# Optimization experiments

Measured on AMD Instinct MI355X. Metric: run time of the kernel, lower is better.

## Reference

```python
"""Hybrid decoder layer: macaron SwiGLU pair around parallel head groups
(forgetting attention + gated linear attention) with sandwich RMSNorm and
gated per-layer input embeddings.

Inputs:  x (BATCH, SEQ, D_MODEL) float32, p (DEPTH, BATCH, SEQ, 256) float32,
         per-layer weights stacked on a leading DEPTH axis.
Output:  (BATCH, SEQ, D_MODEL).
"""
import jax, jax.numpy as jnp
from jax import lax
import numpy as np

D_MODEL = 4096
BATCH = 1
SEQ = 8192
DEPTH = 1

PLE_DIM = 256
D_FF = 11008
EPS = 1e-6
MACARON_WEIGHT = 0.5
FOX_HEAD_DIM = 128
FOX_WIDTH = D_MODEL // 2
FOX_HEADS = FOX_WIDTH // FOX_HEAD_DIM
Q_BLOCK = 128
GLA_WIDTH = D_MODEL - FOX_WIDTH
GLA_HEADS = 4
GLA_HEAD_V = GLA_WIDTH // GLA_HEADS
GLA_KEY_WIDTH = GLA_WIDTH // 2
GLA_HEAD_K = GLA_KEY_WIDTH // GLA_HEADS
GLA_GATE_RANK = 16
GLA_TAU = 16.0
GLA_CHUNK = 64
IN_SPLIT_SIZES = (FOX_WIDTH, FOX_WIDTH, FOX_WIDTH, FOX_HEADS,
                  GLA_KEY_WIDTH, GLA_KEY_WIDTH, GLA_WIDTH, GLA_WIDTH, GLA_GATE_RANK)
W_IN_COLS = 3 * FOX_WIDTH + FOX_HEADS + 2 * GLA_KEY_WIDTH + 2 * GLA_WIDTH + GLA_GATE_RANK


def rms_norm(x, g):
    xf = x.astype(jnp.float32)
    y = xf * lax.rsqrt(jnp.mean(xf * xf, axis=-1, keepdims=True) + EPS)
    return (y * g.astype(jnp.float32)).astype(x.dtype)


def swiglu(x, w_gate, w_up, w_down):
    return (jax.nn.silu(x @ w_gate) * (x @ w_up)) @ w_down


def forgetting_attention(q, k, v, log_f):
    """Causal softmax attention with logit bias sum_{s<j<=t} log f_j.
    q,k,v: (B,S,H,dh); log_f: (B,S,H) float32. Returns (B,S,H,dh)."""
    B, S, H, dh = q.shape
    n_blk = S // Q_BLOCK
    scale = dh ** -0.5
    qf = jnp.transpose(q, (0, 2, 1, 3)).astype(jnp.float32) * scale
    kf = jnp.transpose(k, (0, 2, 1, 3)).astype(jnp.float32)
    vf = jnp.transpose(v, (0, 2, 1, 3)).astype(jnp.float32)
    c = jnp.transpose(jnp.cumsum(log_f, axis=1), (0, 2, 1))
    k_pos = jnp.arange(S)

    def block(i):
        start = i * Q_BLOCK
        qb = lax.dynamic_slice_in_dim(qf, start, Q_BLOCK, axis=2)
        cb = lax.dynamic_slice_in_dim(c, start, Q_BLOCK, axis=2)
        s = jnp.einsum('bhqd,bhkd->bhqk', qb, kf) + cb[..., :, None] - c[:, :, None, :]
        q_pos = start + jnp.arange(Q_BLOCK)
        s = jnp.where(k_pos[None, :] <= q_pos[:, None], s, -jnp.inf)
        pr = jax.nn.softmax(s, axis=-1)
        return jnp.einsum('bhqk,bhkd->bhqd', pr, vf)

    o = lax.map(block, jnp.arange(n_blk))
    o = jnp.transpose(o, (1, 0, 3, 2, 4)).reshape(B, S, H, dh)
    return o.astype(q.dtype)


def gla_chunked(q, k, v, log_a):
    """Gated linear attention S_t = diag(a_t) S_{t-1} + k_t^T v_t, o_t = q_t S_t,
    evaluated chunk-wise. q,k,log_a: (B,S,H,dk); v: (B,S,H,dv). Returns float32 (B,S,H,dv)."""
    B, S, H, dk = q.shape
    dv = v.shape[-1]
    C = GLA_CHUNK
    n = S // C

    def chunks(t):
        return jnp.transpose(t.astype(jnp.float32).reshape(B, n, C, H, t.shape[-1]), (0, 3, 1, 2, 4))

    qc = chunks(q) * (dk ** -0.5)
    kc = chunks(k)
    vc = chunks(v)
    b = jnp.cumsum(chunks(log_a), axis=3)
    b_last = b[:, :, :, -1:, :]
    q_dec = qc * jnp.exp(b)
    k_inv = kc * jnp.exp(-b)
    k_to_end = kc * jnp.exp(b_last - b)
    causal = jnp.tril(jnp.ones((C, C), dtype=bool))
    A = jnp.where(causal, jnp.einsum('bhnqd,bhnkd->bhnqk', q_dec, k_inv), 0.0)
    o_intra = jnp.einsum('bhnqk,bhnke->bhnqe', A, vc)

    def step(state, inp):
        qd, kd, vv, dl = inp
        o = jnp.einsum('bhcd,bhde->bhce', qd, state)
        state = jnp.exp(dl)[..., None] * state + jnp.einsum('bhcd,bhce->bhde', kd, vv)
        return state, o

    xs = (jnp.transpose(q_dec, (2, 0, 1, 3, 4)),
          jnp.transpose(k_to_end, (2, 0, 1, 3, 4)),
          jnp.transpose(vc, (2, 0, 1, 3, 4)),
          jnp.transpose(b_last[:, :, :, 0, :], (2, 0, 1, 3)))
    state0 = jnp.zeros((B, H, dk, dv), jnp.float32)
    _, o_inter = lax.scan(step, state0, xs)
    o = o_intra + jnp.transpose(o_inter, (1, 2, 0, 3, 4))
    return jnp.transpose(o, (0, 2, 3, 1, 4)).reshape(B, S, H, dv)


def _w(key, shape, fan_in):
    return jax.random.normal(key, shape, jnp.float32) * (fan_in ** -0.5)


def _g(key, shape):
    return 1.0 + 0.02 * jax.random.normal(key, shape, jnp.float32)


def setup_inputs(seed: int = 0) -> dict:
    key = jax.random.key(seed)
    ks = jax.random.split(key, 23)
    L = DEPTH
    return {
        "x": jax.random.normal(ks[0], (BATCH, SEQ, D_MODEL), jnp.float32),
        "p": jax.random.normal(ks[1], (DEPTH, BATCH, SEQ, PLE_DIM), jnp.float32),
        "ffn1_norm_pre": _g(ks[2], (L, D_MODEL)),
        "ffn1_w_gate": _w(ks[3], (L, D_MODEL, D_FF), D_MODEL),
        "ffn1_w_up": _w(ks[4], (L, D_MODEL, D_FF), D_MODEL),
        "ffn1_w_down": _w(ks[5], (L, D_FF, D_MODEL), D_FF),
        "ffn1_norm_post": _g(ks[6], (L, D_MODEL)),
        "mix_norm_pre": _g(ks[7], (L, D_MODEL)),
        "w_in": _w(ks[8], (L, D_MODEL, W_IN_COLS), D_MODEL),
        "fox_b_f": 0.1 * jax.random.normal(ks[9], (L, FOX_HEADS), jnp.float32),
        "gla_w_gate": _w(ks[10], (L, GLA_GATE_RANK, GLA_KEY_WIDTH), GLA_GATE_RANK),
        "gla_b_gate": 0.1 * jax.random.normal(ks[11], (L, GLA_KEY_WIDTH), jnp.float32),
        "gla_norm_g": _g(ks[12], (L, GLA_HEAD_V)),
        "w_o": _w(ks[13], (L, D_MODEL, D_MODEL), D_MODEL),
        "mix_norm_post": _g(ks[14], (L, D_MODEL)),
        "ffn2_norm_pre": _g(ks[15], (L, D_MODEL)),
        "ffn2_w_gate": _w(ks[16], (L, D_MODEL, D_FF), D_MODEL),
        "ffn2_w_up": _w(ks[17], (L, D_MODEL, D_FF), D_MODEL),
        "ffn2_w_down": _w(ks[18], (L, D_FF, D_MODEL), D_FF),
        "ffn2_norm_post": _g(ks[19], (L, D_MODEL)),
        "ple_w_proj": _w(ks[20], (L, PLE_DIM, D_MODEL), PLE_DIM),
        "ple_norm": _g(ks[21], (L, D_MODEL)),
        "ple_w_gate": _w(ks[22], (L, D_MODEL, D_MODEL), D_MODEL),
    }


def reference(x, p, ffn1_norm_pre, ffn1_w_gate, ffn1_w_up, ffn1_w_down, ffn1_norm_post,
              mix_norm_pre, w_in, fox_b_f, gla_w_gate, gla_b_gate, gla_norm_g, w_o, mix_norm_post,
              ffn2_norm_pre, ffn2_w_gate, ffn2_w_up, ffn2_w_down, ffn2_norm_post,
              ple_w_proj, ple_norm, ple_w_gate):
    B, S, _ = x.shape
    offsets = np.cumsum(IN_SPLIT_SIZES)[:-1].tolist()
    h = x
    for i in range(DEPTH):
        f1 = swiglu(rms_norm(h, ffn1_norm_pre[i]), ffn1_w_gate[i], ffn1_w_up[i], ffn1_w_down[i])
        h = h + MACARON_WEIGHT * rms_norm(f1, ffn1_norm_post[i])

        a = rms_norm(h, mix_norm_pre[i])
        proj = a @ w_in[i]
        fq, fk, fv, ff, gq, gk, gv, gr, glr = jnp.split(proj, offsets, axis=-1)

        log_f = jax.nn.log_sigmoid((ff + fox_b_f[i]).astype(jnp.float32))
        o_fox = forgetting_attention(fq.reshape(B, S, FOX_HEADS, FOX_HEAD_DIM),
                                     fk.reshape(B, S, FOX_HEADS, FOX_HEAD_DIM),
                                     fv.reshape(B, S, FOX_HEADS, FOX_HEAD_DIM), log_f)

        log_a = jax.nn.log_sigmoid((glr @ gla_w_gate[i] + gla_b_gate[i]).astype(jnp.float32)) / GLA_TAU
        o_gla = gla_chunked(gq.reshape(B, S, GLA_HEADS, GLA_HEAD_K),
                            gk.reshape(B, S, GLA_HEADS, GLA_HEAD_K),
                            gv.reshape(B, S, GLA_HEADS, GLA_HEAD_V),
                            log_a.reshape(B, S, GLA_HEADS, GLA_HEAD_K))
        o_gla = rms_norm(o_gla, gla_norm_g[i]).astype(h.dtype) * jax.nn.silu(gr).reshape(B, S, GLA_HEADS, GLA_HEAD_V)

        mixed = jnp.concatenate([o_fox.reshape(B, S, FOX_WIDTH).astype(h.dtype),
                                 o_gla.reshape(B, S, GLA_WIDTH)], axis=-1)
        h = h + rms_norm(mixed @ w_o[i], mix_norm_post[i])

        f2 = swiglu(rms_norm(h, ffn2_norm_pre[i]), ffn2_w_gate[i], ffn2_w_up[i], ffn2_w_down[i])
        h = h + MACARON_WEIGHT * rms_norm(f2, ffn2_norm_post[i])

        e = rms_norm(p[i] @ ple_w_proj[i], ple_norm[i])
        h = h + e * jax.nn.sigmoid(h @ ple_w_gate[i])
    return h
```

## Files before the change

### kernel.hip

```cpp
#include <hip/hip_runtime.h>
#include <cstdio>
#include <cstdint>
namespace pg8 {
#define PG8_LAS __attribute__((address_space(3)))
typedef unsigned short bf16_t;
typedef short bf16x8 __attribute__((ext_vector_type(8)));
typedef float f32x4 __attribute__((ext_vector_type(4)));
typedef unsigned u32x4 __attribute__((ext_vector_type(4)));
constexpr int BM = 256, BK = 64, HALF = 128, HTB = HALF * BK * 2  , STAGE_BYTES = 8 * HTB, NXCD = 8, WGM = 8;

__host__ __device__ __forceinline__ int lds_byte(int r, int c) { const int st = (r >> 4) * 2 + (c >> 5), rr = r & 15, cc = c & 31, ob = rr * 64 + cc * 2; return st * 1024 + (ob ^ (((ob >> 9) & 1) << 5)); }
__host__ __device__ __forceinline__ void stage_rc(int b, int& R, int& C) { const int st = b / 1024, sb = b % 1024, swz = sb ^ (((sb >> 9) & 1) << 5); R = (st >> 1) * 16 + swz / 64; C = (st & 1) * 32 + (swz % 64) / 2; }
__host__ __device__ __forceinline__ int perm32(int rho) { const int n = rho >> 4, i = rho & 15; return 8 * (i >> 2) + 4 * n + (i & 3); }

struct Unit { int pm, pn; };
struct Gemm { const bf16_t* A; const bf16_t* Bt; int M, N, K; };

struct StaticOrder {
    int nM, nN, nwg, G, c;
    __host__ __device__ void init(int M, int N, int G_, int c_) { nM = M / BM; nN = N / BM; nwg = nM * nN; G = G_; c = c_; }
    __host__ __device__ bool next(int i, Unit& u) const {
        const long L = (long)i * G + c; if (L >= nwg) return false;
        int wgid = (int)L; { const int q = nwg / NXCD, r = nwg % NXCD, xcd = wgid % NXCD, off = wgid / NXCD; wgid = (xcd < r ? xcd * (q + 1) : r * (q + 1) + (xcd - r) * q) + off; }
        const int nig = WGM * nN, gid = wgid / nig, fm = gid * WGM, gsz = (nM - fm) < WGM ? (nM - fm) : WGM;
// ... 303 lines not shown

__device__ __forceinline__ XcdBarrier xcd_barrier_post(unsigned* bar, volatile LAS unsigned* st) {
    XcdBarrier b; b.bar = bar; b.x = xb_xcc_id(); b.st = st;
    if (threadIdx.x == 0) (void)xb_add(&bar[XB_XCNT(b.x)], 1u);
    return b;
}
__device__ __forceinline__ void xcd_barrier_complete(unsigned* bar, unsigned x, unsigned& nloc, unsigned& nx) {
    const unsigned G = gridDim.x * gridDim.y * gridDim.z;
    unsigned sum, cnt, mine, sp = 0u;
    for (;;) {
        sum = 0u; cnt = 0u; mine = 0u;
#pragma unroll
        for (unsigned j = 0; j < 16; ++j) { const unsigned c = xb_ld(&bar[XB_XCNT(j)]); sum += c; cnt += (c > 0u) ? 1u : 0u; mine = (j == x) ? c : mine; }
        if (sum == G) break;
        __builtin_amdgcn_s_sleep(1);
        if ((++sp & 255u) == 0u) { if (xb_ld(&bar[XB_TMO])) break; if (sp > XB_SPIN_CAP) { atomicAdd(&bar[XB_TMO], 1u); break; } }
    }
    nloc = mine > 0u ? mine : 1u; nx = cnt > 0u ? cnt : 1u;
}

__device__ __forceinline__ void xcd_barrier(const XcdBarrier& b) {
    asm volatile("s_waitcnt vmcnt(0)" ::: "memory");
    __syncthreads();
    if (threadIdx.x == 0) {
        unsigned* bar = b.bar;
        __builtin_amdgcn_s_waitcnt(0);
        unsigned nloc = b.st[0], nx = b.st[1];
        if (nloc == 0u) { xcd_barrier_complete(bar, b.x, nloc, nx); b.st[0] = nloc; b.st[1] = nx; }
        const unsigned old = xb_add(&bar[XB_XSUB(b.x)], 1u);
        const unsigned gen = old / nloc;
        if (old + 1u == (gen + 1u) * nloc) {
            __builtin_amdgcn_fence(__ATOMIC_RELEASE, "agent");
            asm volatile("s_waitcnt vmcnt(0)" ::: "memory");
            const unsigned og = xb_add(&bar[XB_TOP], 1u);
            const unsigned tg = og / nx;
            if (og + 1u == (tg + 1u) * nx) xb_add(&bar[XB_TOPGEN], 1u);
            else XB_SPIN(xb_ld(&bar[XB_TOPGEN]) == tg, bar);
            __builtin_amdgcn_fence(__ATOMIC_ACQUIRE, "agent");
            xb_add(&bar[XB_XGEN(b.x)], 1u);
            asm volatile("s_waitcnt vmcnt(0)" ::: "memory");
        } else {
            XB_SPIN(xb_ld(&bar[XB_XGEN(b.x)]) == gen, bar);
            __builtin_amdgcn_fence(__ATOMIC_ACQUIRE, "agent");
            asm volatile("s_waitcnt vmcnt(0)" ::: "memory");
        }
    }
    __syncthreads();
}


struct Frame {
    LAS unsigned char* lds;
    volatile LAS unsigned* MISC;
    gu32* ctl;
    int tid, lane, wave;
    int vcu, G;
};
__device__ __forceinline__ float wave_sum(float v) {
#pragma unroll
    for (int o = 1; o < 64; o <<= 1) v += __shfl_xor(v, o);
    return v;
}
template <class RowMap>
__device__ __forceinline__ void p0_transpose_item(const float* W, int N, int K, LAS float* scr, int kb, int nb, int lane, const RowMap& rm) {
    const int k0 = 64 * kb, n0 = 32 * nb;
#pragma unroll 8
    for (int i = 0; i < 32; ++i) { const int kk = 2 * i + (lane >> 5); scr[kk * 33 + (lane & 31)] = W[(size_t)(k0 + kk) * N + n0 + (lane & 31)]; }
    LDS_WAIT(); asm volatile("" ::: "memory");
    const int c = lane & 7;
#pragma unroll
    for (int j = 0; j < 4; ++j) { const int n = (lane >> 3) + 8 * j; const LAS float* s = scr + (8 * c) * 33 + n;
        v4u o; o.x = pk2(s[0 * 33], s[1 * 33]); o.y = pk2(s[2 * 33], s[3 * 33]); o.z = pk2(s[4 * 33], s[5 * 33]); o.w = pk2(s[6 * 33], s[7 * 33]);
        *(GAS v4u*)(rm(n0 + n) + k0 + 8 * c) = o; }
    LDS_WAIT(); asm volatile("" ::: "memory");
}
struct RmPlain { bf16* WT; int K; __device__ __forceinline__ bf16* operator()(int n) const { return WT + (size_t)n * K; } };
struct RmGateUp { bf16* WT; int up; __device__ __forceinline__ bf16* operator()(int n) const { return WT + (size_t)(256 * (n >> 7) + 128 * up + (n & 127)) * DM; } };
struct RmWin { bf16* WT; bf16* SK;
    __device__ __forceinline__ bf16* operator()(int n) const {
        if (n < 6144) return WT + (size_t)n * DM;
        if (n < 6160) return SK + (size_t)(n - 6144) * DM;
        if (n < 12304) return WT + (size_t)(n - 16) * DM;
        return SK + (size_t)(16 + n - 12304) * DM; } };

__device__ __forceinline__ void norm_row_to_bf16(const float* xrow, const float* g, bf16* orow, int lane) {
    const GAS f32x4* xr = (const GAS f32x4*)xrow + lane; const GAS f32x4* gr = (const GAS f32x4*)g + lane;
    f32x4 v[16]; float s = 0.f;
#pragma unroll
    for (int j = 0; j < 16; ++j) { v[j] = xr[64 * j]; s += (v[j].x * v[j].x + v[j].y * v[j].y) + (v[j].z * v[j].z + v[j].w * v[j].w); }
    const float rstd = 1.f / sqrtf(wave_sum(s) * (1.f / DM) + EPS);
    GAS v2u* o8 = (GAS v2u*)orow + lane;
#pragma unroll
    for (int j = 0; j < 16; ++j) { const f32x4 gg = gr[64 * j]; v2u w; w.x = pk2(v[j].x * rstd * gg.x, v[j].y * rstd * gg.y); w.y = pk2(v[j].z * rstd * gg.z, v[j].w * rstd * gg.w); o8[64 * j] = w; }
}
template <bool NORM2>
__device__ __forceinline__ void resid_row(const float* frow, const float* baserow, float wgt, const float* g1, const float* g2, float* hout, bf16* bout, int lane) {
    const GAS f32x4* fr = (const GAS f32x4*)frow + lane; const GAS f32x4* br = (const GAS f32x4*)baserow + lane;
    const GAS f32x4* g1r = (const GAS f32x4*)g1 + lane; const GAS f32x4* g2r = (const GAS f32x4*)g2 + lane;
    f32x4 v[16]; float s = 0.f;
#pragma unroll
    for (int j = 0; j < 16; ++j) { v[j] = fr[64 * j]; s += (v[j].x * v[j].x + v[j].y * v[j].y) + (v[j].z * v[j].z + v[j].w * v[j].w); }
    const float rw = wgt / sqrtf(wave_sum(s) * (1.f / DM) + EPS);
    float s2 = 0.f; GAS f32x4* ho = (GAS f32x4*)hout + lane;
#pragma unroll
    for (int j = 0; j < 16; ++j) { const f32x4 b = br[64 * j], gg = g1r[64 * j]; v[j] = b + v[j] * rw * gg; ho[64 * j] = v[j];
        s2 += (v[j].x * v[j].x + v[j].y * v[j].y) + (v[j].z * v[j].z + v[j].w * v[j].w);
        if ((j & 3) == 3) asm volatile("" ::: "memory"); }
    GAS v2u* o8 = (GAS v2u*)bout + lane;
    if (NORM2) { const float r2 = 1.f / sqrtf(wave_sum(s2) * (1.f / DM) + EPS);
#pragma unroll
        for (int j = 0; j < 16; ++j) { const f32x4 gg = g2r[64 * j]; v2u w; w.x = pk2(v[j].x * r2 * gg.x, v[j].y * r2 * gg.y); w.y = pk2(v[j].z * r2 * gg.z, v[j].w * r2 * gg.w); o8[64 * j] = w;
            if ((j & 7) == 7) asm volatile("" ::: "memory"); } }
    else {
#pragma unroll
        for (int j = 0; j < 16; ++j) { v2u w; w.x = pk2(v[j].x, v[j].y); w.y = pk2(v[j].z, v[j].w); o8[64 * j] = w; } }
}

__device__ __forceinline__ void skinny_gemm(Frame& F, const bf16* XN, const bf16* WSK, float* FFGLR) {
    LAS float* red = (LAS float*)(F.lds + RING_OFF);
    const int r = F.lane & 31, h = F.lane >> 5;
    for (int blk = F.vcu; blk < S / 32; blk += F.G) {
        const bf16* ap = XN + (size_t)(blk * 32 + r) * DM + F.wave * 512 + 8 * h; const bf16* bp = WSK + (size_t)r * DM + F.wave * 512 + 8 * h;
        f32x16 acc = {};
#pragma unroll 8
        for (int ks = 0; ks < 32; ++ks) { const bf16x8 a = *(const GAS bf16x8*)(ap + ks * 16), b = *(const GAS bf16x8*)(bp + ks * 16);
            acc = __builtin_amdgcn_mfma_f32_32x32x16_bf16(a, b, acc, 0, 0, 0); }
        __syncthreads();
#pragma unroll
        for (int i = 0; i < 16; ++i) red[(F.wave * 32 + ((i & 3) + 8 * (i >> 2) + 4 * h)) * 33 + r] = acc[i];
        __syncthreads();
        for (int e = F.tid; e < 1024; e += NWAVES * 64) { const int row = e >> 5, col = e & 31; float s = 0.f;
#pragma unroll
            for (int w = 0; w < 8; ++w) s += red[(w * 32 + row) * 33 + col];
            FFGLR[(size_t)(blk * 32 + row) * 32 + col] = s; }
    }
    __syncthreads();
}


__device__ __forceinline__ void fox_norms(Frame& F, const bf16* Q, const bf16* K, gu32* NRM) {
    const int gw_ = F.vcu * NWAVES + F.wave, ngw = F.G * NWAVES, sub = F.lane >> 4, l16 = F.lane & 15;
    for (int hd = 0; hd < FH; ++hd) { float mq = 0.f, mk = 0.f;
        for (int r0 = gw_ * 4; r0 < S; r0 += ngw * 4) { const size_t o = ((size_t)hd * S + r0 + sub) * FD + l16 * 8;
            const v4u a = *(const GAS v4u*)(Q + o), b = *(const GAS v4u*)(K + o);
            float sq = bflo(a.x) * bflo(a.x) + bfhi(a.x) * bfhi(a.x) + bflo(a.y) * bflo(a.y) + bfhi(a.y) * bfhi(a.y) + bflo(a.z) * bflo(a.z) + bfhi(a.z) * bfhi(a.z) + bflo(a.w) * bflo(a.w) + bfhi(a.w) * bfhi(a.w);
            float sk = bflo(b.x) * bflo(b.x) + bfhi(b.x) * bfhi(b.x) + bflo(b.y) * bflo(b.y) + bfhi(b.y) * bfhi(b.y) + bflo(b.z) * bflo(b.z) + bfhi(b.z) * bfhi(b.z) + bflo(b.w) * bflo(b.w) + bfhi(b.w) * bfhi(b.w);
#pragma unroll
            for (int o2 = 1; o2 < 16; o2 <<= 1) { sq += __shfl_xor(sq, o2); sk += __shfl_xor(sk, o2); }
            mq = fmaxf(mq, sq); mk = fmaxf(mk, sk); }
        mq = fmaxf(mq, __shfl_xor(mq, 16)); mq = fmaxf(mq, __shfl_xor(mq, 32)); mk = fmaxf(mk, __shfl_xor(mk, 16)); mk = fmaxf(mk, __shfl_xor(mk, 32));
        if (F.lane == 0) { __hip_atomic_fetch_max(NRM + 2 * hd, __builtin_bit_cast(unsigned, mq), RLX_AGENT); __hip_atomic_fetch_max(NRM + 2 * hd + 1, __builtin_bit_cast(unsigned, mk), RLX_AGENT); } }
}
constexpr float CF_SCALE = SIMPLE_ATTN ? 1.0f : 11.313708498984761f;
__device__ __forceinline__ void fox_prep(Frame& F, const float* FFGLR, const float* bfv, float* cf) {
    LAS float* sc = (LAS float*)(F.lds + RING_OFF);
    for (int hd = F.vcu; hd < FH; hd += F.G) {
        const float b = bfv[hd]; const int t0 = F.tid * 16; float v[16]; float run = 0.f;
#pragma unroll
        for (int j = 0; j < 16; ++j) { run += log_sigmoid_f(FFGLR[(size_t)(t0 + j) * 32 + hd] + b); v[j] = run; }
        float inc = run;
#pragma unroll
        for (int o = 1; o < 64; o <<= 1) { const float n = __shfl_up(inc, o); if (F.lane >= o) inc += n; }
        __syncthreads();
        if (F.lane == 63) sc[512 + F.wave] = inc;
        __syncthreads();
        float woff = 0.f;
// ... 257 lines not shown
    SWRITE_HV(0); SBAR();
    if (NT > 1) { SLOAD_H(Kh, Vh, Ch, KBASE(1)); CLOAD(Ch, KBASE(1), 1); }
    SBAR(); qkt<0>(pA0, pA1, K_lds, CK_lds, r32, hi, Qw, cq);
    MASKT(pA0, pA1, 0); partialSM(pA0, pA1, m_reg, mnA, alA);
    if (NT > 1) { VMW(); SWRITE_H(1); }
    __syncthreads();
#define HALF_STEP(PX0, PX1, mnX, alX, PY0, PY1, alY, t, KB, VB, SB) do {                                                      \
        SBAR(); qkt<KB>(PX0, PX1, K_lds, CK_lds, r32, hi, Qw, cq);                                             \
        finishSM(PY0, PY1, alY, l_reg, pa0, pa1, pa2, pa3); SBAR();                                                           \
        if ((t) + 1 < NT) { SLOAD_H(Kh, Vh, Ch, KBASE((t) + 1)); CLOAD(Ch, KBASE((t) + 1), SB); SBAR(); }                                               \
        pv_tile<VB>(o, vb0, pa0, pa1, pa2, pa3); MASKT(PX0, PX1, (t)); partialSM(PX0, PX1, m_reg, mnX, alX);                                        \
        __syncthreads();                                                                                                      \
        if ((t) + 1 < NT) { VMW(); SWRITE_H(SB); }                                                                          \
        RESC(alX); __syncthreads(); } while (0)
    for (int t = 1; t + 1 < NT; t += 2) {
        HALF_STEP(pB0, pB1, mnB, alB, pA0, pA1, alA, t, 1, 0, 0);
        HALF_STEP(pA0, pA1, mnA, alA, pB0, pB1, alB, t + 1, 0, 1, 1);
    }
    const bool even = (NT & 1) == 0;
    if (even) { SBAR(); qkt<1>(pB0, pB1, K_lds, CK_lds, r32, hi, Qw, cq); SBAR(); }
    { const bf16* nK = B.K + (size_t)nxt.hd * SEQ * D; const bf16* nV = B.V + (size_t)nxt.hd * SEQ * D; const float* nC = B.C + (size_t)nxt.hd * SEQ;
      SLOAD_H(nK, nV, nC, kbn); CLOAD(nC, kbn, 0); } SBAR();
    finishSM(pA0, pA1, alA, l_reg, pa0, pa1, pa2, pa3); SBAR();
    pv_tile<0>(o, vb0, pa0, pa1, pa2, pa3);
    if (even) { MASKT(pB0, pB1, NT - 1); partialSM(pB0, pB1, m_reg, mnB, alB); __syncthreads(); RESC(alB);
        finishSM(pB0, pB1, alB, l_reg, pa0, pa1, pa2, pa3); SBAR(); pv_tile<1>(o, vb0, pa0, pa1, pa2, pa3); }
    SBAR();
    bf16x8 qt[8];
#pragma unroll
    for (int d0 = 0; d0 < 8; ++d0) qt[d0] = ld8(B.Q + (size_t)nxt.hd * SEQ * D + (size_t)(nxt.P0 + wid * QBLK + r32) * D + d0 * 16 + hi * 8);
    S.cq = (B.C + (size_t)nxt.hd * SEQ)[nxt.P0 + wid * QBLK + r32];
    SBAR(); SEAM_K0();
    if (hi == 0) li_l[r32] = l_reg; asm volatile("s_waitcnt lgkmcnt(0)" ::: "memory");
    float rli[16];
#pragma unroll
    for (int r = 0; r < 16; ++r) rli[r] = __builtin_amdgcn_rcpf(li_l[crow(r, hi)]);
    bf16* Ow = B.O + cur.hd * D + (size_t)(cur.P0 + wid * QBLK) * LDO;
#pragma unroll
    for (int r = 0; r < 16; ++r) { const int orow = crow(r, hi);
#pragma unroll
        for (int d0 = 0; d0 < 4; ++d0) { const float v = o[d0][r] * rli[r];
            const float vn = __shfl_xor(v, 1);
            if ((r32 & 1) == 0) *(unsigned*)(Ow + (size_t)orow * LDO + d0 * 32 + r32) = cvtpk(v, vn); } }
    SBAR();
#pragma unroll
    for (int d0 = 0; d0 < 8; ++d0) *(bf16x8*)(Qw + KSWZ(r32, ((d0 & 3) * 16 + hi * 8) * 2) + (d0 >> 2) * 128) = qt[d0];
    __syncthreads();
#undef RESC
#undef KBASE
#undef MASKT
#undef SEAM_K0
#undef HALF_STEP
}
#undef ROW
#undef VMW
#undef VMWN
#undef SLOAD_H
#undef CLOAD
#undef SWRITE_HK
#undef SWRITE_HV
#undef SWRITE_H
#undef KSWZ
#undef SBAR
}
#endif

#if !SIMPLE_ATTN
__device__ __forceinline__ int fox_jlo(const float* CS, const gu32* NRM, int hd, int P0, int lane) {
    const float qm2 = __builtin_bit_cast(float, __hip_atomic_load(NRM + 2 * hd, RLX_AGENT)), km2 = __builtin_bit_cast(float, __hip_atomic_load(NRM + 2 * hd + 1, RLX_AGENT));
    const float braw = 30.0f * 11.313708498984761f + 2.0f * sqrtf(qm2 * km2) * 1.0001f + 1.0f;
    const float* c = CS + (size_t)hd * S; const float c0 = c[P0]; const int jd = P0 >> 6;
    const int j0 = lane, j1 = lane + 64;
    const bool p0 = j0 <= jd && (c0 - c[64 * (j0 <= jd ? j0 : jd) + 63] > -braw), p1 = j1 <= jd && (c0 - c[64 * (j1 <= jd ? j1 : jd) + 63] > -braw);
    const unsigned long long b0 = __ballot(p0), b1 = __ballot(p1);
    int jl = b0 ? __builtin_ctzll(b0) : (b1 ? 64 + __builtin_ctzll(b1) : jd);
    return __builtin_amdgcn_readfirstlane(jl < jd ? jl : jd);
}
__device__ __forceinline__ fa::BlockRef fox_ref(int item, int pass, int jl0, int jl1) {
    const int y = item & 15, qb = pass ? 31 - y : y; fa::BlockRef r; r.hd = (item >> 4) & 15; r.P0 = qb * fa::QB; r.jlo = pass ? jl1 : jl0;
    return r;
}
__device__ __forceinline__ void fox_phase(Frame& F, char* lds, const bf16* Q, const bf16* K, const bf16* V, const float* CS, const gu32* NRM, bf16* MIX) {
    constexpr int NITEMS = FH * 16 * (PROBE_REPEAT == 61 ? 2 : 1);
    int item = F.vcu; if (item >= NITEMS) return;
    int pass = 0;
    const fa::Bases B{Q, K, V, CS, MIX};
    int jl0 = fox_jlo(CS, NRM, (item >> 4) & 15, (item & 15) * fa::QB, F.lane), jl1 = fox_jlo(CS, NRM, (item >> 4) & 15, (31 - (item & 15)) * fa::QB, F.lane);
    fa::BlockRef cur = fox_ref(item, 0, jl0, jl1);
    fa::Seam Sm;
    fa::fox_prime(B, cur, lds, Sm);
    for (;;) {
        const bool more_pass = pass == 0, more_item = item + F.G < NITEMS, last = !more_pass && !more_item;
        int itn = item, passn = pass + 1;
        if (!more_pass) { passn = 0; itn = more_item ? item + F.G : item;
            if (more_item) { jl0 = fox_jlo(CS, NRM, (itn >> 4) & 15, (itn & 15) * fa::QB, F.lane); jl1 = fox_jlo(CS, NRM, (itn >> 4) & 15, (31 - (itn & 15)) * fa::QB, F.lane); } }
        const fa::BlockRef nxt = last ? cur : fox_ref(itn, passn, jl0, jl1);
        fa::fox_block(B, cur, nxt, lds, Sm);
        if (last) break;
        cur = nxt; item = itn; pass = passn;
    }
}
#endif

#if !SIMPLE_GLA
constexpr int GP_GLR = 0, GP_TOT = 4096, GP_QD = 6144, GP_KI = GP_QD + 64 * 528, GP_KET = GP_KI + 64 * 528, GP_AS = GP_KET + 256 * 144, GP_END = GP_AS + 64 * 144;
static_assert(GP_END <= 131072, "gla prep LDS");
__device__ __forceinline__ void gla_prep(Frame& F, const bf16* GQ, const bf16* GK, const bf16* GV, const float* FFGLR, const float* Wg, const float* bg,
                                         bf16* QDF, bf16* KEF, bf16* AMF, bf16* VTF, float* DL) {
    LAS float* glr = (LAS float*)(F.lds + GP_GLR); LAS float* tot = (LAS float*)(F.lds + GP_TOT);
    LAS unsigned char* QD = F.lds + GP_QD; LAS unsigned char* KI = F.lds + GP_KI; LAS unsigned char* KET = F.lds + GP_KET; LAS unsigned char* AS = F.lds + GP_AS;
    const int tid = F.tid, lane = F.lane, r = lane & 31, hh = lane >> 5;
    for (int job = F.vcu; job < NCH * GH; job += F.G) {
        const int n = job >> 2, h = job & 3, t0 = n * GC;
        __syncthreads();
        for (int e = tid; e < 1024; e += NWAVES * 64) glr[e] = FFGLR[(size_t)(t0 + (e >> 4)) * 32 + 16 + (e & 15)];
        {
            const int c = tid, slice = c >> 5, cr = c & 31; const bf16* vp = GV + (size_t)t0 * GVW + h * GDV + c;
            bf16* vo = VTF + ((size_t)((n * 4 + h) * 16 + slice) * 4) * 512 + cr * 8;
#pragma unroll
            for (int ks = 0; ks < 4; ++ks)
#pragma unroll
                for (int half = 0; half < 2; ++half) { unsigned short e[8];
#pragma unroll
                    for (int j = 0; j < 8; ++j) e[j] = vp[(size_t)(16 * ks + 8 * half + j) * GVW];
                    v4u o; o.x = e[0] | ((unsigned)e[1] << 16); o.y = e[2] | ((unsigned)e[3] << 16); o.z = e[4] | ((unsigned)e[5] << 16); o.w = e[6] | ((unsigned)e[7] << 16);
                    *(GAS v4u*)(vo + ks * 512 + half * 256) = o; }
        }
        __syncthreads();
        const int d = tid & 255, th = tid >> 8, col = h * GDK + d;
        float bcum[32];
        {   float wg[16];
#pragma unroll
            for (int q = 0; q < 16; ++q) wg[q] = Wg[q * GKW + col];
            const float bgv = bg[col]; float run = 0.f;
#pragma unroll
            for (int i = 0; i < 32; ++i) { const int t = th * 32 + i; float z = bgv;
#pragma unroll
                for (int q = 0; q < 16; ++q) z += glr[t * 16 + q] * wg[q];
                run += log_sigmoid_f(z) * 0.0625f; bcum[i] = run; }
            tot[th * 256 + d] = run; }
        __syncthreads();
        const float tot0 = tot[d], blast = tot0 + tot[256 + d], boff = th ? tot0 : 0.f;
        if (th == 1) DL[(size_t)(n * 4 + h) * 256 + d] = __expf(blast);
        {   const bf16* qp = GQ + (size_t)(t0 + th * 32) * GKW + col; const bf16* kp = GK + (size_t)(t0 + th * 32) * GKW + col;
            unsigned kew[4];
#pragma unroll
            for (int i = 0; i < 32; ++i) { const int t = th * 32 + i; const float bb = bcum[i] + boff, qv = bf2f(qp[(size_t)i * GKW]), kv = bf2f(kp[(size_t)i * GKW]);
                const float eb = __expf(bb), qd = qv * 0.0625f * eb, ki = kv * __expf(-bb), ke = kv * __expf(blast - bb);
                *(LAS unsigned short*)(QD + t * 528 + d * 2) = (unsigned short)f2bf(qd);
                *(LAS unsigned short*)(KI + t * 528 + d * 2) = (unsigned short)f2bf(ki);
                const unsigned kb = f2bf(ke);
                if (i & 1) kew[(i >> 1) & 3] |= kb << 16; else kew[(i >> 1) & 3] = kb;
                if ((i & 7) == 7) { v4u o; o.x = kew[0]; o.y = kew[1]; o.z = kew[2]; o.w = kew[3]; *(LAS v4u*)(KET + d * 144 + (t - 7) * 2) = o; } }
        }
        __syncthreads();
        {
            const int r16 = lane & 15, g = lane >> 4;
#pragma unroll
            for (int tt = 0; tt < 2; ++tt) { const int T = 2 * F.wave + tt, mti = T >> 2, nti = T & 3;
                f32x4 acc = {0.f, 0.f, 0.f, 0.f};
#pragma unroll
                for (int ks = 0; ks < 8; ++ks) { const bf16x8 a = *(const LAS bf16x8*)(QD + (mti * 16 + r16) * 528 + (ks * 32 + 8 * g) * 2), b = *(const LAS bf16x8*)(KI + (nti * 16 + r16) * 528 + (ks * 32 + 8 * g) * 2);
                    acc = __builtin_amdgcn_mfma_f32_16x16x32_bf16(a, b, acc, 0, 0, 0); }
#pragma unroll
                for (int i = 0; i < 4; ++i) { const int tq = mti * 16 + 4 * g + i, tk = nti * 16 + r16;
                    *(LAS unsigned short*)(AS + tq * 144 + tk * 2) = (unsigned short)f2bf(tk <= tq ? acc[i] : 0.f); } }
        }
        __syncthreads();
        {   const size_t jb = (size_t)(n * 4 + h);
            { const int f = tid >> 6, mt = f >> 2, ks = f & 3;
              *(GAS v4u*)(AMF + (jb * 8 + f) * 512 + lane * 8) = *(const LAS v4u*)(AS + (32 * mt + r) * 144 + (16 * ks + 8 * hh) * 2); }
#pragma unroll
            for (int i = 0; i < 4; ++i) { const int f = (tid >> 6) + 8 * i;
                { const int w = f >> 2, mt = (f >> 1) & 1, s = f & 1; const LAS unsigned char* src = QD + (32 * mt + r) * 528 + (32 * w + 16 * s + 4 * hh) * 2;
                  const v2u lo = *(const LAS v2u*)src, hi = *(const LAS v2u*)(src + 16); v4u o; o.x = lo.x; o.y = lo.y; o.z = hi.x; o.w = hi.y;
                  *(GAS v4u*)(QDF + (jb * 32 + f) * 512 + lane * 8) = o; }
                { const int w = f >> 2, ks = f & 3;
// ... 10 lines not shown
    return __builtin_bit_cast(bf16x8, p);
}
__device__ __forceinline__ void gla_scan(Frame& F, const bf16* QDF, const bf16* KEF, const bf16* AMF, const bf16* VTF, const float* DL, float* OGLA) {
    LAS float* P = (LAS float*)(F.lds + RING_OFF);
    const int tid = F.tid, lane = F.lane, w = F.wave, r = lane & 31, hh = lane >> 5;
    for (int job = F.vcu; job < GH * 16; job += F.G) {
        const int h = job >> 4, sl = job & 15;
        const GAS char* qb = (const GAS char*)QDF + ((size_t)h * 32 + w * 4) * 1024;
        const GAS char* kb = (const GAS char*)KEF + ((size_t)h * 32 + w * 4) * 1024;
        const GAS char* ab = (const GAS char*)AMF + ((size_t)h * 8 + (w & 1) * 4 + (w >> 1)) * 1024;
        const GAS char* vb = (const GAS char*)VTF + (((size_t)h * 16 + sl) * 4) * 1024;
        const GAS char* db = (const GAS char*)DL + (h * 256 + 32 * w) * 4;
        GAS char* ob = (GAS char*)OGLA + ((size_t)h * GDV + sl * 32) * 4;
        unsigned lo16 = lane * 16, lod = hh * 16, loo = ((tid >> 5) * 4 * GVW + (tid & 31)) * 4;
        asm volatile("" : "+v"(lo16), "+v"(lod), "+v"(loo));
        f32x16 St = {};
        GlaSet A, B;
#define GLA_LOAD(X, n_) do { const size_t n__ = (size_t)(n_); \
            const GAS char* q__ = qb + n__ * 131072; const GAS char* k__ = kb + n__ * 131072; const GAS char* v__ = vb + n__ * 262144; const GAS char* d__ = db + n__ * 4096; \
            _Pragma("unroll") for (int i_ = 0; i_ < 4; ++i_) { X.qd[i_] = *(const GAS bf16x8*)(q__ + i_ * 1024 + lo16); X.ke[i_] = *(const GAS bf16x8*)(k__ + i_ * 1024 + lo16); \
                X.vt[i_] = *(const GAS bf16x8*)(v__ + i_ * 1024 + lo16); X.dl[i_] = *(const GAS f32x4*)(d__ + 32 * i_ + lod); } \
            X.am = *(const GAS bf16x8*)(ab + n__ * 32768 + lo16); X.vx = *(const GAS bf16x8*)(v__ + (w >> 1) * 1024 + lo16); } while (0)
#define GLA_STEP(X, n_) do { \
            const bf16x8 xs0 = pack_bf8(St, 0), xs1 = pack_bf8(St, 1); f32x16 O0 = {}, O1 = {}; \
            O0 = __builtin_amdgcn_mfma_f32_32x32x16_bf16(X.qd[0], xs0, O0, 0, 0, 0); O1 = __builtin_amdgcn_mfma_f32_32x32x16_bf16(X.qd[2], xs0, O1, 0, 0, 0); \
            O0 = __builtin_amdgcn_mfma_f32_32x32x16_bf16(X.qd[1], xs1, O0, 0, 0, 0); O1 = __builtin_amdgcn_mfma_f32_32x32x16_bf16(X.qd[3], xs1, O1, 0, 0, 0); \
            if (w & 1) O1 = __builtin_amdgcn_mfma_f32_32x32x16_bf16(X.am, X.vx, O1, 0, 0, 0); else O0 = __builtin_amdgcn_mfma_f32_32x32x16_bf16(X.am, X.vx, O0, 0, 0, 0); \
            _Pragma("unroll") for (int g_ = 0; g_ < 4; ++g_) _Pragma("unroll") for (int i_ = 0; i_ < 4; ++i_) St[4 * g_ + i_] *= X.dl[g_][i_]; \
            _Pragma("unroll") for (int ks_ = 0; ks_ < 4; ++ks_) St = __builtin_amdgcn_mfma_f32_32x32x16_bf16(X.ke[ks_], X.vt[ks_], St, 0, 0, 0); \
            { LAS float* Pw = P + ((n_) & 1) * GS_PB + w * GS_PW + r * 68 + 4 * hh; \
              _Pragma("unroll") for (int g_ = 0; g_ < 4; ++g_) { *(LAS f32x4*)(Pw + 8 * g_) = (f32x4){O0[4 * g_], O0[4 * g_ + 1], O0[4 * g_ + 2], O0[4 * g_ + 3]}; \
                  *(LAS f32x4*)(Pw + 32 + 8 * g_) = (f32x4){O1[4 * g_], O1[4 * g_ + 1], O1[4 * g_ + 2], O1[4 * g_ + 3]}; } } \
            __syncthreads(); \
            { const LAS float* Pr = P + ((n_) & 1) * GS_PB + (tid & 31) * 68 + (tid >> 5) * 4; f32x4 s_ = *(const LAS f32x4*)Pr; \
              _Pragma("unroll") for (int w_ = 1; w_ < 8; ++w_) s_ += *(const LAS f32x4*)(Pr + w_ * GS_PW); \
              GAS char* o_ = ob + (size_t)(n_) * (GC * GVW * 4); *(GAS float*)(o_ + loo) = s_[0]; *(GAS float*)(o_ + GVW * 4 + loo) = s_[1]; *(GAS float*)(o_ + 2 * GVW * 4 + loo) = s_[2]; *(GAS float*)(o_ + 3 * GVW * 4 + loo) = s_[3]; } } while (0)
        __syncthreads();
        GLA_LOAD(A, 0);
        for (int n = 0; n < NCH; n += 2) {
            GLA_LOAD(B, n + 1);
            GLA_STEP(A, n);
            if (n + 2 < NCH) GLA_LOAD(A, n + 2);
            GLA_STEP(B, n + 1);
        }
#undef GLA_LOAD
#undef GLA_STEP
    }
    __syncthreads();
}
#endif

struct Args { const float* in[23]; float* out; unsigned char* ws; int ph_lo, ph_hi, li, pad; };
__global__ void __launch_bounds__(NWAVES * 64, 2) fwd(Args args) {
    extern __shared__ __attribute__((aligned(16))) unsigned char lds[];
    Frame F;
    F.lds = (LAS unsigned char*)lds;
    F.MISC = (volatile LAS unsigned*)(F.lds + MISC_OFF);
    F.tid = threadIdx.x; F.lane = F.tid & 63; F.wave = __builtin_amdgcn_readfirstlane(F.tid >> 6);
    F.G = gridDim.x; { const int bx = blockIdx.x; F.vcu = (F.G % 8 == 0) ? (bx % 8) * (F.G / 8) + bx / 8 : bx; }
    unsigned char* ws = args.ws;
    F.ctl = (gu32*)(ws + WS_CTL);
    for (int u = F.tid; u < (LDS_BYTES - LDSCTL_OFF) / 4; u += NWAVES * 64) ((LAS unsigned*)(F.lds + LDSCTL_OFF))[u] = 0u;
    __syncthreads();
    XcdBarrier bar; bar.bar = (unsigned*)(F.ctl + CW_BAR); bar.x = 0; bar.st = nullptr;
    if (ONE_LAUNCH) bar = xcd_barrier_post((unsigned*)(F.ctl + CW_BAR), F.MISC + 8);
#define GRID_BAR() do { if (ONE_LAUNCH) xcd_barrier(bar); } while (0)
    const int lo = args.ph_lo, hi = args.ph_hi;
#define IN(k) (lo <= (k) && (k) < hi)
#define PHASE_BEGIN() do { int t_ = threadIdx.x; asm volatile("" : "+v"(t_)); F.tid = t_; F.lane = t_ & 63; F.wave = __builtin_amdgcn_readfirstlane(t_ >> 6); } while (0)
#define BOTH(k) (IN(k) && IN((k) + 1))
#define REP(k) for (int rep_ = 0; rep_ < ((PROBE_REPEAT) == (k) ? 2 : 1); ++rep_)
#define gw (F.vcu * NWAVES + F.wave)
#define NGW (F.G * NWAVES)
    const float* x = args.in[0];
    bf16* W1GU = (bf16*)(ws + WS_W1GU); bf16* W1D = (bf16*)(ws + WS_W1D); bf16* W2GU = (bf16*)(ws + WS_W2GU); bf16* W2D = (bf16*)(ws + WS_W2D);
    bf16* WIN = (bf16*)(ws + WS_WIN); bf16* WSK = (bf16*)(ws + WS_WSK); bf16* WO = (bf16*)(ws + WS_WO); bf16* WPG = (bf16*)(ws + WS_WPG); bf16* WPP = (bf16*)(ws + WS_WPP);
    float* H = (float*)(ws + WS_H); float* Fb = (float*)(ws + WS_F); bf16* XN = (bf16*)(ws + WS_XN); bf16* MIX = (bf16*)(ws + WS_MIX); bf16* ACT = (bf16*)(ws + WS_ACT);
    bf16* Qb = (bf16*)(ws + WS_Q); bf16* Kb = (bf16*)(ws + WS_K); bf16* Vb = (bf16*)(ws + WS_V);
    bf16* GQ = (bf16*)(ws + WS_GQ); bf16* GK = (bf16*)(ws + WS_GK); bf16* GV = (bf16*)(ws + WS_GV); bf16* GR = (bf16*)(ws + WS_GR);
    float* CF = (float*)(ws + WS_MISC); float* FFGLR = (float*)(ws + WS_MISC + 1 * MiB); float* RSTDE = (float*)(ws + WS_WSK + 512 * 1024);
    float* OGLA = (float*)(ws + WS_OGLA); float* ERAW = (float*)(ws + WS_ERAW); bf16* PBF = (bf16*)(ws + WS_PBF);

    if (IN(0)) { PHASE_BEGIN(); REP(0) {
        LAS float* scr = (LAS float*)(F.lds + RING_OFF + F.wave * 16384);
        constexpr int I_GU = (DM / 64) * (DFF / 32), I_D = (DFF / 64) * (DM / 32), I_IN = (DM / 64) * (WIN_COLS / 32), I_SQ = (DM / 64) * (DM / 32), I_PP = (PLE / 64) * (DM / 32);
        constexpr int NITEMS = 4 * I_GU + 2 * I_D + I_IN + 2 * I_SQ + I_PP;
        for (int it = gw; it < NITEMS; it += NGW) {
            int r = it;
            if (r < I_GU) { p0_transpose_item(args.in[3], DFF, DM, scr, r / (DFF / 32), r % (DFF / 32), F.lane, RmGateUp{W1GU, 0}); continue; } r -= I_GU;
            if (r < I_GU) { p0_transpose_item(args.in[4], DFF, DM, scr, r / (DFF / 32), r % (DFF / 32), F.lane, RmGateUp{W1GU, 1}); continue; } r -= I_GU;
            if (r < I_D) { p0_transpose_item(args.in[5], DM, DFF, scr, r / (DM / 32), r % (DM / 32), F.lane, RmPlain{W1D, DFF}); continue; } r -= I_D;
            if (r < I_GU) { p0_transpose_item(args.in[16], DFF, DM, scr, r / (DFF / 32), r % (DFF / 32), F.lane, RmGateUp{W2GU, 0}); continue; } r -= I_GU;
            if (r < I_GU) { p0_transpose_item(args.in[17], DFF, DM, scr, r / (DFF / 32), r % (DFF / 32), F.lane, RmGateUp{W2GU, 1}); continue; } r -= I_GU;
            if (r < I_D) { p0_transpose_item(args.in[18], DM, DFF, scr, r / (DM / 32), r % (DM / 32), F.lane, RmPlain{W2D, DFF}); continue; } r -= I_D;
            if (r < I_IN) { p0_transpose_item(args.in[8], WIN_COLS, DM, scr, r / (WIN_COLS / 32), r % (WIN_COLS / 32), F.lane, RmWin{WIN, WSK}); continue; } r -= I_IN;
            if (r < I_SQ) { p0_transpose_item(args.in[13], DM, DM, scr, r / (DM / 32), r % (DM / 32), F.lane, RmPlain{WO, DM}); continue; } r -= I_SQ;
            if (r < I_SQ) { p0_transpose_item(args.in[22], DM, DM, scr, r / (DM / 32), r % (DM / 32), F.lane, RmPlain{WPG, DM}); continue; } r -= I_SQ;
            p0_transpose_item(args.in[20], DM, PLE, scr, r / (DM / 32), r % (DM / 32), F.lane, RmPlain{WPP, PLE});
        }
        for (int m = gw; m < S; m += NGW) norm_row_to_bf16(x + (size_t)m * DM, args.in[2], XN + (size_t)m * DM, F.lane);
        { const float* p = args.in[1]; const int gt = F.vcu * NWAVES * 64 + F.tid, NT = F.G * NWAVES * 64;
          for (int i = gt; i < S * PLE / 4; i += NT) { const f32x4 v = ((const GAS f32x4*)p)[i]; v2u w; w.x = pk2(v.x, v.y); w.y = pk2(v.z, v.w); ((GAS v2u*)PBF)[i] = w; } }
        }
        if (BOTH(0)) GRID_BAR();
    }
    if (IN(1)) { PHASE_BEGIN(); REP(1) {
        pg8::Gemm g{XN, W1GU, S, 2 * DFF, DM}; pg8::StaticOrder So; So.init(S, 2 * DFF, F.G, (int)blockIdx.x);
        pg8::EpiSwiGLU E{ACT, DFF};
        pg8::gemm_phase<pg8::EpiSwiGLU, pg8::StaticOrder, true, true>(F.lds + RING_OFF, g, So, E);
        }
        if (BOTH(1)) GRID_BAR();
    }
    if (IN(2)) { PHASE_BEGIN(); REP(2) {
        pg8::Gemm g{ACT, W1D, S, DM, DFF}; pg8::StaticOrder So; So.init(S, DM, F.G, (int)blockIdx.x);
        pg8::EpiF32 E{Fb, DM};
        pg8::gemm_phase<pg8::EpiF32, pg8::StaticOrder, true, true>(F.lds + RING_OFF, g, So, E);
        }
        if (BOTH(2)) GRID_BAR();
    }
    if (IN(3)) { PHASE_BEGIN(); REP(3) {
        for (int m = gw; m < S; m += NGW) resid_row<true>(Fb + (size_t)m * DM, x + (size_t)m * DM, 0.5f, args.in[6], args.in[7], H + (size_t)m * DM, XN + (size_t)m * DM, F.lane);
        }
        if (BOTH(3)) GRID_BAR();
    }
    if (IN(4)) { PHASE_BEGIN(); REP(4) {
        pg8::Gemm g{XN, WIN, S, NWIN, DM}; pg8::StaticOrder So; So.init(S, NWIN, F.G, (int)blockIdx.x);
        pg8::EpiWin E{Qb, S};
        pg8::gemm_phase<pg8::EpiWin, pg8::StaticOrder, true, true>(F.lds + RING_OFF, g, So, E);
        skinny_gemm(F, XN, WSK, FFGLR);
        }
        if (BOTH(4)) GRID_BAR();
    }
    if (IN(5)) { PHASE_BEGIN(); REP(5) {
        fox_prep(F, FFGLR, args.in[9], CF);
#if !SIMPLE_ATTN
        fox_norms(F, Qb, Kb, F.ctl + CW_NRM);
#endif
#if !SIMPLE_GLA
        gla_prep(F, GQ, GK, GV, FFGLR, args.in[10], args.in[11], (bf16*)(ws + WS_QDEC), (bf16*)(ws + WS_KTE), (bf16*)(ws + WS_AM), (bf16*)(ws + WS_VT), (float*)(ws + WS_MISC + 2560 * 1024));
#endif
        }
        if (BOTH(5)) GRID_BAR();
    }
    if (IN(6)) { PHASE_BEGIN(); REP(6) {
#if SIMPLE_GLA
        gla_simple(F, GQ, GK, GV, FFGLR, args.in[10], args.in[11], OGLA);
#else
        gla_scan(F, (const bf16*)(ws + WS_QDEC), (const bf16*)(ws + WS_KTE), (const bf16*)(ws + WS_AM), (const bf16*)(ws + WS_VT), (const float*)(ws + WS_MISC + 2560 * 1024), OGLA);
#if PROBE_REPEAT == 60
        gla_scan(F, (const bf16*)(ws + WS_QDEC), (const bf16*)(ws + WS_KTE), (const bf16*)(ws + WS_AM), (const bf16*)(ws + WS_VT), (const float*)(ws + WS_MISC + 2560 * 1024), OGLA);
#endif
#endif
#if SIMPLE_ATTN
        attn_simple(F, Qb, Kb, Vb, CF, MIX);
#else
        fox_phase(F, (char*)lds + RING_OFF, Qb, Kb, Vb, CF, (const gu32*)(F.ctl + CW_NRM), MIX);
#endif
        }
        if (BOTH(6)) GRID_BAR();
    }
    if (IN(7)) { PHASE_BEGIN(); REP(7) {
        gla_post(F, OGLA, GR, args.in[12], MIX);
        }
        if (BOTH(7)) GRID_BAR();
    }
    if (IN(8)) { PHASE_BEGIN(); REP(8) {
        pg8::Gemm g{MIX, WO, S, DM, DM}; pg8::StaticOrder So; So.init(S, DM, F.G, (int)blockIdx.x);
        pg8::EpiF32 E{Fb, DM};
        pg8::gemm_phase<pg8::EpiF32, pg8::StaticOrder, true, true>(F.lds + RING_OFF, g, So, E);
        }
        if (BOTH(8)) GRID_BAR();
    }
    if (IN(9)) { PHASE_BEGIN(); REP(9) {
        for (int m = gw; m < S; m += NGW) resid_row<true>(Fb + (size_t)m * DM, H + (size_t)m * DM, 1.0f, args.in[14], args.in[15], H + (size_t)m * DM, XN + (size_t)m * DM, F.lane);
        }
        if (BOTH(9)) GRID_BAR();
    }
    if (IN(10)) { PHASE_BEGIN(); REP(10) {
        pg8::Gemm g{XN, W2GU, S, 2 * DFF, DM}; pg8::StaticOrder So; So.init(S, 2 * DFF, F.G, (int)blockIdx.x);
        pg8::EpiSwiGLU E{ACT, DFF};
        pg8::gemm_phase<pg8::EpiSwiGLU, pg8::StaticOrder, true, true>(F.lds + RING_OFF, g, So, E);
        }
        if (BOTH(10)) GRID_BAR();
    }
    if (IN(11)) { PHASE_BEGIN(); REP(11) {
        { pg8::Gemm g{ACT, W2D, S, DM, DFF}; pg8::StaticOrder So; So.init(S, DM, F.G, (int)blockIdx.x);
          pg8::EpiF32 E{Fb, DM};
          pg8::gemm_phase<pg8::EpiF32, pg8::StaticOrder, true, true>(F.lds + RING_OFF, g, So, E); }
        { pg8::Gemm g{PBF, WPP, S, DM, PLE}; pg8::StaticOrder So; So.init(S, DM, F.G, (int)blockIdx.x);
          pg8::EpiF32 E{ERAW, DM};
          pg8::gemm_phase<pg8::EpiF32, pg8::StaticOrder, true, true>(F.lds + RING_OFF, g, So, E); }
        }
        if (BOTH(11)) GRID_BAR();
    }
    if (IN(12)) { PHASE_BEGIN(); REP(12) {
        for (int m = gw; m < S; m += NGW) {
            resid_row<false>(Fb + (size_t)m * DM, H + (size_t)m * DM, 0.5f, args.in[19], args.in[19], H + (size_t)m * DM, XN + (size_t)m * DM, F.lane);
            const GAS f32x4* er = (const GAS f32x4*)(ERAW + (size_t)m * DM) + F.lane; float s = 0.f;
#pragma unroll
            for (int j = 0; j < 16; ++j) { const f32x4 v = er[64 * j]; s += (v.x * v.x + v.y * v.y) + (v.z * v.z + v.w * v.w); }
            s = wave_sum(s); if (F.lane == 0) RSTDE[m] = 1.f / sqrtf(s * (1.f / DM) + EPS);
        }
        }
        if (BOTH(12)) GRID_BAR();
    }
    if (IN(13)) { PHASE_BEGIN(); REP(13) {
        pg8::Gemm g{XN, WPG, S, DM, DM}; pg8::StaticOrder So; So.init(S, DM, F.G, (int)blockIdx.x);
        pg8::EpiPleGate E{H, ERAW, RSTDE, args.in[21], args.out, DM};
        pg8::gemm_phase<pg8::EpiPleGate, pg8::StaticOrder, true, true>(F.lds + RING_OFF, g, So, E);
        }
    }
#undef IN
#undef gw
#undef NGW
#undef PHASE_BEGIN
#undef BOTH
#undef GRID_BAR
}

extern "C" void kernel_launch(void* const* d_in, const int* in_sizes, int n_in, void* d_out, int out_size, void* d_ws, size_t ws_size, hipStream_t stream) {
    static int grid = 0;
    if (grid == 0) {
        if (n_in != 23 || in_sizes[0] != S * DM || out_size != S * DM || ws_size < WS_END) {
            fprintf(stderr, "kernel_launch: built for 23 inputs, x/out of %d floats, >= %zu bytes of workspace; got n_in %d, in0 %d, out %d, ws %zu; nothing launched\n", S * DM, (size_t)WS_END, n_in, n_in > 0 ? in_sizes[0] : -1, out_size, ws_size);
            grid = -1; return; }
        int dev = 0, cus = 0, per_cu = 0;
        if (hipGetDevice(&dev) != hipSuccess || hipDeviceGetAttribute(&cus, hipDeviceAttributeMultiprocessorCount, dev) != hipSuccess) { fprintf(stderr, "kernel_launch: device query failed\n"); grid = -1; return; }
        if (hipFuncSetAttribute((const void*)fwd, hipFuncAttributeMaxDynamicSharedMemorySize, LDS_BYTES) != hipSuccess) { fprintf(stderr, "kernel_launch: hipFuncSetAttribute failed\n"); grid = -1; return; }
        if (hipOccupancyMaxActiveBlocksPerMultiprocessor(&per_cu, (const void*)fwd, NWAVES * 64, LDS_BYTES) != hipSuccess || per_cu < 1)
            fprintf(stderr, "kernel_launch: note: occupancy query reports %d workgroups per CU\n", per_cu);
        (void)hipGetLastError();
        grid = cus;
    }
    if (grid < 0) return;
    if (hipMemsetAsync((char*)d_ws + WS_CTL, 0, CTL_ZERO_BYTES, stream) != hipSuccess) { fprintf(stderr, "kernel_launch: hipMemsetAsync failed\n"); return; }
    Args a{};
    for (int i = 0; i < 23; ++i) a.in[i] = (const float*)d_in[i];
    a.out = (float*)d_out; a.ws = (unsigned char*)d_ws;
    if (ONE_LAUNCH) {
// ... 10 lines not shown
```

Before: 6.094 ms.

## Defer late weight conversions into attention phase on non-scan workgroups

Phase 0 now transposes and converts only the weights needed early (first FFN and input projection). Workgroups in phase 6 are split: the first NSCAN run the GLA scan and the rest run forgetting attention, then convert the remaining weights (second FFN, output, PLE). This removes conversion work from the serial prologue and hides it behind the GLA scan. The risk is that dedicating workgroups to one task unbalances phase 6 and lengthens it.

```diff
diff --git a/kernel.hip b/kernel.hip
--- a/kernel.hip
+++ b/kernel.hip
@@ -409,6 +409,28 @@
         if (n < 6160) return SK + (size_t)(n - 6144) * DM;
         if (n < 12304) return WT + (size_t)(n - 16) * DM;
         return SK + (size_t)(16 + n - 12304) * DM; } };
+
+constexpr int NSCAN = GH * 16;
+constexpr int CV_GU = (DM / 64) * (DFF / 32), CV_D = (DFF / 64) * (DM / 32), CV_IN = (DM / 64) * (WIN_COLS / 32), CV_SQ = (DM / 64) * (DM / 32), CV_PP = (PLE / 64) * (DM / 32);
+constexpr int CV_EARLY = 2 * CV_GU + CV_D + CV_IN, CV_ALL = CV_EARLY + 2 * CV_GU + CV_D + 2 * CV_SQ + CV_PP;
+__device__ __forceinline__ void convert_items(Frame& F, const float* const* in, unsigned char* ws, int first, int last, int wv, int nwv) {
+    LAS float* scr = (LAS float*)(F.lds + RING_OFF + F.wave * 16384);
+    bf16* W1GU = (bf16*)(ws + WS_W1GU); bf16* W1D = (bf16*)(ws + WS_W1D); bf16* W2GU = (bf16*)(ws + WS_W2GU); bf16* W2D = (bf16*)(ws + WS_W2D);
+    bf16* WIN = (bf16*)(ws + WS_WIN); bf16* WSK = (bf16*)(ws + WS_WSK); bf16* WO = (bf16*)(ws + WS_WO); bf16* WPG = (bf16*)(ws + WS_WPG); bf16* WPP = (bf16*)(ws + WS_WPP);
+    for (int it = first + wv; it < last; it += nwv) {
+        int r = it;
+        if (r < CV_GU) { p0_transpose_item(in[3], DFF, DM, scr, r / (DFF / 32), r % (DFF / 32), F.lane, RmGateUp{W1GU, 0}); continue; } r -= CV_GU;
+        if (r < CV_GU) { p0_transpose_item(in[4], DFF, DM, scr, r / (DFF / 32), r % (DFF / 32), F.lane, RmGateUp{W1GU, 1}); continue; } r -= CV_GU;
+        if (r < CV_D) { p0_transpose_item(in[5], DM, DFF, scr, r / (DM / 32), r % (DM / 32), F.lane, RmPlain{W1D, DFF}); continue; } r -= CV_D;
+        if (r < CV_IN) { p0_transpose_item(in[8], WIN_COLS, DM, scr, r / (WIN_COLS / 32), r % (WIN_COLS / 32), F.lane, RmWin{WIN, WSK}); continue; } r -= CV_IN;
+        if (r < CV_GU) { p0_transpose_item(in[16], DFF, DM, scr, r / (DFF / 32), r % (DFF / 32), F.lane, RmGateUp{W2GU, 0}); continue; } r -= CV_GU;
+        if (r < CV_GU) { p0_transpose_item(in[17], DFF, DM, scr, r / (DFF / 32), r % (DFF / 32), F.lane, RmGateUp{W2GU, 1}); continue; } r -= CV_GU;
+        if (r < CV_D) { p0_transpose_item(in[18], DM, DFF, scr, r / (DM / 32), r % (DM / 32), F.lane, RmPlain{W2D, DFF}); continue; } r -= CV_D;
+        if (r < CV_SQ) { p0_transpose_item(in[13], DM, DM, scr, r / (DM / 32), r % (DM / 32), F.lane, RmPlain{WO, DM}); continue; } r -= CV_SQ;
+        if (r < CV_SQ) { p0_transpose_item(in[22], DM, DM, scr, r / (DM / 32), r % (DM / 32), F.lane, RmPlain{WPG, DM}); continue; } r -= CV_SQ;
+        p0_transpose_item(in[20], DM, PLE, scr, r / (DM / 32), r % (DM / 32), F.lane, RmPlain{WPP, PLE});
+    }
+}
 
 __device__ __forceinline__ void norm_row_to_bf16(const float* xrow, const float* g, bf16* orow, int lane) {
     const GAS f32x4* xr = (const GAS f32x4*)xrow + lane; const GAS f32x4* gr = (const GAS f32x4*)g + lane;
@@ -832,7 +854,7 @@
 }
 __device__ __forceinline__ void fox_phase(Frame& F, char* lds, const bf16* Q, const bf16* K, const bf16* V, const float* CS, const gu32* NRM, bf16* MIX) {
     constexpr int NITEMS = FH * 16 * (PROBE_REPEAT == 61 ? 2 : 1);
-    int item = F.vcu; if (item >= NITEMS) return;
+    const int nw = SIMPLE_GLA ? F.G : F.G - NSCAN; int item = SIMPLE_GLA ? F.vcu : F.vcu - NSCAN; if (item >= NITEMS) return;
     int pass = 0;
     const fa::Bases B{Q, K, V, CS, MIX};
     int jl0 = fox_jlo(CS, NRM, (item >> 4) & 15, (item & 15) * fa::QB, F.lane), jl1 = fox_jlo(CS, NRM, (item >> 4) & 15, (31 - (item & 15)) * fa::QB, F.lane);
@@ -840,9 +862,9 @@
     fa::Seam Sm;
     fa::fox_prime(B, cur, lds, Sm);
     for (;;) {
-        const bool more_pass = pass == 0, more_item = item + F.G < NITEMS, last = !more_pass && !more_item;
+        const bool more_pass = pass == 0, more_item = item + nw < NITEMS, last = !more_pass && !more_item;
         int itn = item, passn = pass + 1;
-        if (!more_pass) { passn = 0; itn = more_item ? item + F.G : item;
+        if (!more_pass) { passn = 0; itn = more_item ? item + nw : item;
             if (more_item) { jl0 = fox_jlo(CS, NRM, (itn >> 4) & 15, (itn & 15) * fa::QB, F.lane); jl1 = fox_jlo(CS, NRM, (itn >> 4) & 15, (31 - (itn & 15)) * fa::QB, F.lane); } }
         const fa::BlockRef nxt = last ? cur : fox_ref(itn, passn, jl0, jl1);
         fa::fox_block(B, cur, nxt, lds, Sm);
@@ -1019,22 +1041,7 @@
     float* OGLA = (float*)(ws + WS_OGLA); float* ERAW = (float*)(ws + WS_ERAW); bf16* PBF = (bf16*)(ws + WS_PBF);
 
     if (IN(0)) { PHASE_BEGIN(); REP(0) {
-        LAS float* scr = (LAS float*)(F.lds + RING_OFF + F.wave * 16384);
-        constexpr int I_GU = (DM / 64) * (DFF / 32), I_D = (DFF / 64) * (DM / 32), I_IN = (DM / 64) * (WIN_COLS / 32), I_SQ = (DM / 64) * (DM / 32), I_PP = (PLE / 64) * (DM / 32);
-        constexpr int NITEMS = 4 * I_GU + 2 * I_D + I_IN + 2 * I_SQ + I_PP;
-        for (int it = gw; it < NITEMS; it += NGW) {
-            int r = it;
-            if (r < I_GU) { p0_transpose_item(args.in[3], DFF, DM, scr, r / (DFF / 32), r % (DFF / 32), F.lane, RmGateUp{W1GU, 0}); continue; } r -= I_GU;
-            if (r < I_GU) { p0_transpose_item(args.in[4], DFF, DM, scr, r / (DFF / 32), r % (DFF / 32), F.lane, RmGateUp{W1GU, 1}); continue; } r -= I_GU;
-            if (r < I_D) { p0_transpose_item(args.in[5], DM, DFF, scr, r / (DM / 32), r % (DM / 32), F.lane, RmPlain{W1D, DFF}); continue; } r -= I_D;
-            if (r < I_GU) { p0_transpose_item(args.in[16], DFF, DM, scr, r / (DFF / 32), r % (DFF / 32), F.lane, RmGateUp{W2GU, 0}); continue; } r -= I_GU;
-            if (r < I_GU) { p0_transpose_item(args.in[17], DFF, DM, scr, r / (DFF / 32), r % (DFF / 32), F.lane, RmGateUp{W2GU, 1}); continue; } r -= I_GU;
-            if (r < I_D) { p0_transpose_item(args.in[18], DM, DFF, scr, r / (DM / 32), r % (DM / 32), F.lane, RmPlain{W2D, DFF}); continue; } r -= I_D;
-            if (r < I_IN) { p0_transpose_item(args.in[8], WIN_COLS, DM, scr, r / (WIN_COLS / 32), r % (WIN_COLS / 32), F.lane, RmWin{WIN, WSK}); continue; } r -= I_IN;
-            if (r < I_SQ) { p0_transpose_item(args.in[13], DM, DM, scr, r / (DM / 32), r % (DM / 32), F.lane, RmPlain{WO, DM}); continue; } r -= I_SQ;
-            if (r < I_SQ) { p0_transpose_item(args.in[22], DM, DM, scr, r / (DM / 32), r % (DM / 32), F.lane, RmPlain{WPG, DM}); continue; } r -= I_SQ;
-            p0_transpose_item(args.in[20], DM, PLE, scr, r / (DM / 32), r % (DM / 32), F.lane, RmPlain{WPP, PLE});
-        }
+        convert_items(F, args.in, ws, 0, CV_EARLY, gw, NGW);
         for (int m = gw; m < S; m += NGW) norm_row_to_bf16(x + (size_t)m * DM, args.in[2], XN + (size_t)m * DM, F.lane);
         { const float* p = args.in[1]; const int gt = F.vcu * NWAVES * 64 + F.tid, NT = F.G * NWAVES * 64;
           for (int i = gt; i < S * PLE / 4; i += NT) { const f32x4 v = ((const GAS f32x4*)p)[i]; v2u w; w.x = pk2(v.x, v.y); w.y = pk2(v.z, v.w); ((GAS v2u*)PBF)[i] = w; } }
@@ -1083,15 +1090,21 @@
 #if SIMPLE_GLA
         gla_simple(F, GQ, GK, GV, FFGLR, args.in[10], args.in[11], OGLA);
 #else
+        if (F.vcu < NSCAN) {
         gla_scan(F, (const bf16*)(ws + WS_QDEC), (const bf16*)(ws + WS_KTE), (const bf16*)(ws + WS_AM), (const bf16*)(ws + WS_VT), (const float*)(ws + WS_MISC + 2560 * 1024), OGLA);
 #if PROBE_REPEAT == 60
         gla_scan(F, (const bf16*)(ws + WS_QDEC), (const bf16*)(ws + WS_KTE), (const bf16*)(ws + WS_AM), (const bf16*)(ws + WS_VT), (const float*)(ws + WS_MISC + 2560 * 1024), OGLA);
 #endif
+        }
 #endif
 #if SIMPLE_ATTN
         attn_simple(F, Qb, Kb, Vb, CF, MIX);
 #else
-        fox_phase(F, (char*)lds + RING_OFF, Qb, Kb, Vb, CF, (const gu32*)(F.ctl + CW_NRM), MIX);
+        if (F.vcu >= NSCAN || SIMPLE_GLA) {
+            fox_phase(F, (char*)lds + RING_OFF, Qb, Kb, Vb, CF, (const gu32*)(F.ctl + CW_NRM), MIX);
+            __syncthreads();
+            convert_items(F, args.in, ws, CV_EARLY, CV_ALL, (F.vcu - NSCAN) * NWAVES + F.wave, (F.G - NSCAN) * NWAVES);
+        }
 #endif
         }
         if (BOTH(6)) GRID_BAR();
```

Result: faster. 5.856 ms (-3.9%).
